# Optimization experiments

Measured on AMD Instinct MI355X. Metric: run time of the kernel, lower is better.

The kernel has to match this reference:

```python
"""One inference step (1 layer) of a hybrid decoder: parallel short gated convolution + mLSTM
matrix memory branches merged by per-channel sigmoid gates, then a squared-ReLU MLP, with
DeepNorm post-LayerNorm residuals. One set of weights serves two request groups.

Inputs:
  x_prompt    (BATCH, SEQ, D_MODEL)        new sequences, positions 0..SEQ-1
  x_sample    (DEC_BATCH, DEC_SEQ, D_MODEL) new tokens at positions PAST_LEN..PAST_LEN+DEC_SEQ-1
  state_conv  (DEPTH, DEC_BATCH, CONV_W-1, D_CONV)    last 2 rows of the conv input C*(W_h x)
  state_C     (DEPTH, DEC_BATCH, N_HEADS, D_HEAD, D_HEAD) stabilised mLSTM matrix memory (k x v)
  state_n     (DEPTH, DEC_BATCH, N_HEADS, D_HEAD)     stabilised mLSTM normaliser vector
  state_m     (DEPTH, DEC_BATCH, N_HEADS)             mLSTM running-max stabiliser
  weights with leading DEPTH axis (see setup_inputs).
Output tuple:
  (y_prompt (BATCH,SEQ,D_MODEL), y_sample (DEC_BATCH,DEC_SEQ,D_MODEL),
   conv_prompt (DEPTH,BATCH,CONV_W-1,D_CONV), conv_sample (DEPTH,DEC_BATCH,CONV_W-1,D_CONV),
   C_prompt (DEPTH,BATCH,N_HEADS,D_HEAD,D_HEAD), C_sample (DEPTH,DEC_BATCH,N_HEADS,D_HEAD,D_HEAD),
   n_prompt (DEPTH,BATCH,N_HEADS,D_HEAD), n_sample (DEPTH,DEC_BATCH,N_HEADS,D_HEAD),
   m_prompt (DEPTH,BATCH,N_HEADS), m_sample (DEPTH,DEC_BATCH,N_HEADS))
"""
import jax, jax.numpy as jnp
from jax import lax

D_MODEL = 1024
BATCH = 8
SEQ = 2048
DEPTH = 1
DEC_BATCH = 128
DEC_SEQ = 4

D_CONV = D_MODEL
CONV_W = 3
N_HEADS = 4
D_HEAD = D_MODEL // N_HEADS
D_MLSTM = N_HEADS * D_HEAD
D_FF = 4 * D_MODEL
CHUNK = 128
LN_EPS = 1e-5
ALPHA = (2.0 * DEPTH) ** 0.25
BETA = (8.0 * DEPTH) ** -0.25
F_BIAS_LO = 3.0
F_BIAS_HI = 6.0
D_IN = 3 * D_CONV + 4 * D_MLSTM + 2 * N_HEADS + 2 * D_MODEL


def _split_points():
    sizes = (D_CONV, D_CONV, D_CONV, D_MLSTM, D_MLSTM, D_MLSTM, D_MLSTM,
             N_HEADS, N_HEADS, D_MODEL, D_MODEL)
    pts, acc = [], 0
    for s in sizes[:-1]:
        acc += s
        pts.append(acc)
    return pts


def layer_norm(x, g, b):
    xf = x.astype(jnp.float32)
    mu = jnp.mean(xf, axis=-1, keepdims=True)
    xc = xf - mu
    var = jnp.mean(xc * xc, axis=-1, keepdims=True)
    y = xc * lax.rsqrt(var + LN_EPS) * g.astype(jnp.float32) + b.astype(jnp.float32)
    return y.astype(x.dtype)


def short_conv(u, buf, w):
    """Causal depthwise conv of width CONV_W. u (B,T,Dc), buf (B,CONV_W-1,Dc), w (CONV_W,Dc)."""
    T = u.shape[1]
    up = jnp.concatenate([buf.astype(u.dtype), u], axis=1)
    y = up[:, 0:T] * w[0]
    for j in range(1, CONV_W):
        y = y + up[:, j:j + T] * w[j]
    return y, up[:, -(CONV_W - 1):]


def mlstm_chunkwise(q, k, v, logi, logf, C0, n0, m0, chunk):
    """Exact per-token mLSTM in chunkwise-parallel form with running-max stabiliser.
    q,k,v (B,T,H,D) f32; logi, logf (B,T,H) f32; C0 (B,H,D,D); n0 (B,H,D); m0 (B,H).
    Returns h (B,T,H,D) and final (C, n, m) in stabilised form."""
    Bsz, T, H, D = q.shape
    nc = T // chunk
    L = chunk

    def to_chunks(a):
        return a.reshape(Bsz, nc, L, H, D).transpose(1, 0, 3, 2, 4)

    def g_chunks(a):
        return a.reshape(Bsz, nc, L, H).transpose(1, 0, 3, 2)

    mask = jnp.tril(jnp.ones((L, L), dtype=bool))

    def step(carry, xs):
        C, n, m = carry
        qc, kc, vc, ic, fc = xs
        b = jnp.cumsum(fc, axis=-1)
        inter = b + m[..., None]
        Dm = b[..., :, None] - b[..., None, :] + ic[..., None, :]
        Dm = jnp.where(mask, Dm, -jnp.inf)
        m_t = jnp.maximum(inter, jnp.max(Dm, axis=-1))
        w_inter = jnp.exp(inter - m_t)
        S = jnp.einsum('bhtd,bhsd->bhts', qc, kc) * jnp.exp(Dm - m_t[..., None])
        num = (w_inter[..., None] * jnp.einsum('bhtd,bhdv->bhtv', qc, C)
               + jnp.einsum('bhts,bhsv->bhtv', S, vc))
        den = w_inter * jnp.einsum('bhtd,bhd->bht', qc, n) + jnp.sum(S, axis=-1)
        h = num / jnp.maximum(jnp.abs(den), jnp.exp(-m_t))[..., None]
        m_new = m_t[..., -1]
        decay = jnp.exp(b[..., -1] + m - m_new)
        ws = jnp.exp(ic + b[..., -1:] - b - m_new[..., None])
        C_new = decay[..., None, None] * C + jnp.einsum('bhs,bhsd,bhsv->bhdv', ws, kc, vc)
        n_new = decay[..., None] * n + jnp.einsum('bhs,bhsd->bhd', ws, kc)
        return (C_new, n_new, m_new), h

    (C, n, m), hs = lax.scan(step, (C0, n0, m0),
                             (to_chunks(q), to_chunks(k), to_chunks(v), g_chunks(logi), g_chunks(logf)))
    h = hs.transpose(1, 0, 3, 2, 4).reshape(Bsz, T, H, D)
    return h, C, n, m


def hybrid_layer(x, conv_buf, C0, n0, m0, chunk, w_in, b_gate, conv_w, w_conv_out, mh_g,
                 w_m_out, w_o, ln1_g, ln1_b, w_ff1, w_ff2, ln2_g, ln2_b):
    Bsz, T, _ = x.shape
    f32 = jnp.float32
    z = x @ w_in
    (bg, cg, hc, q, k, v, o, ig, fg, gc, gm) = jnp.split(z, _split_points(), axis=-1)
    conv, new_buf = short_conv(cg * hc, conv_buf, conv_w)
    y_conv = (bg * conv) @ w_conv_out
    qf = q.reshape(Bsz, T, N_HEADS, D_HEAD).astype(f32)
    kf = k.reshape(Bsz, T, N_HEADS, D_HEAD).astype(f32) * (D_HEAD ** -0.5)
    vf = v.reshape(Bsz, T, N_HEADS, D_HEAD).astype(f32)
    bgf = b_gate.astype(f32)
    logi = ig.astype(f32) + bgf[:N_HEADS]
    logf = jax.nn.log_sigmoid(fg.astype(f32) + bgf[N_HEADS:])
    h, C, n, m = mlstm_chunkwise(qf, kf, vf, logi, logf, C0.astype(f32), n0.astype(f32),
                                 m0.astype(f32), chunk)
    mu = jnp.mean(h, axis=-1, keepdims=True)
    hc_ = h - mu
    h = hc_ * lax.rsqrt(jnp.mean(hc_ * hc_, axis=-1, keepdims=True) + LN_EPS)
    h = h.reshape(Bsz, T, D_MLSTM) * mh_g.astype(f32) * jax.nn.sigmoid(o.astype(f32))
    y_m = h.astype(x.dtype) @ w_m_out
    merged = jax.nn.sigmoid(gc) * y_conv + jax.nn.sigmoid(gm) * y_m
    x1 = layer_norm(ALPHA * x + merged @ w_o, ln1_g, ln1_b)
    hid = jnp.square(jax.nn.relu(x1 @ w_ff1))
    x2 = layer_norm(ALPHA * x1 + hid @ w_ff2, ln2_g, ln2_b)
    dt = x.dtype
    return x2, new_buf.astype(dt), C.astype(dt), n.astype(dt), m.astype(dt)


def setup_inputs(seed: int = 0) -> dict:
    key = jax.random.key(seed)
    ks = jax.random.split(key, 24)
    nrm = lambda kk, shape, s: jax.random.normal(kk, shape, jnp.float32) * s
    f_bias = jnp.linspace(F_BIAS_LO, F_BIAS_HI, N_HEADS, dtype=jnp.float32)
    b_gate = jnp.concatenate([
        nrm(ks[9], (DEPTH, N_HEADS), 0.1),
        f_bias[None, :] + nrm(ks[10], (DEPTH, N_HEADS), 0.1)], axis=-1)
    return {
        "x_prompt": nrm(ks[0], (BATCH, SEQ, D_MODEL), 1.0),
        "x_sample": nrm(ks[1], (DEC_BATCH, DEC_SEQ, D_MODEL), 1.0),
        "state_conv": nrm(ks[2], (DEPTH, DEC_BATCH, CONV_W - 1, D_CONV), 1.0),
        "state_C": nrm(ks[3], (DEPTH, DEC_BATCH, N_HEADS, D_HEAD, D_HEAD), 0.1),
        "state_n": nrm(ks[4], (DEPTH, DEC_BATCH, N_HEADS, D_HEAD), 0.1),
        "state_m": 1.0 + nrm(ks[5], (DEPTH, DEC_BATCH, N_HEADS), 0.5),
        "w_in": nrm(ks[6], (DEPTH, D_MODEL, D_IN), D_MODEL ** -0.5),
        "b_gate": b_gate,
        "conv_w": nrm(ks[7], (DEPTH, CONV_W, D_CONV), CONV_W ** -0.5),
        "w_conv_out": nrm(ks[8], (DEPTH, D_CONV, D_MODEL), BETA * D_CONV ** -0.5),
        "mh_g": 1.0 + nrm(ks[11], (DEPTH, D_MLSTM), 0.02),
        "w_m_out": nrm(ks[12], (DEPTH, D_MLSTM, D_MODEL), BETA * D_MLSTM ** -0.5),
        "w_o": nrm(ks[13], (DEPTH, D_MODEL, D_MODEL), BETA * D_MODEL ** -0.5),
        "ln1_g": 1.0 + nrm(ks[14], (DEPTH, D_MODEL), 0.02),
        "ln1_b": nrm(ks[15], (DEPTH, D_MODEL), 0.02),
        "w_ff1": nrm(ks[16], (DEPTH, D_MODEL, D_FF), BETA * D_MODEL ** -0.5),
        "w_ff2": nrm(ks[17], (DEPTH, D_FF, D_MODEL), BETA * D_FF ** -0.5),
        "ln2_g": 1.0 + nrm(ks[18], (DEPTH, D_MODEL), 0.02),
        "ln2_b": nrm(ks[19], (DEPTH, D_MODEL), 0.02),
    }


def reference(x_prompt, x_sample, state_conv, state_C, state_n, state_m, w_in, b_gate, conv_w,
              w_conv_out, mh_g, w_m_out, w_o, ln1_g, ln1_b, w_ff1, w_ff2, ln2_g, ln2_b):
    dt = x_prompt.dtype
    chunk_p = CHUNK if SEQ % CHUNK == 0 else SEQ
    xp, xs = x_prompt, x_sample
    cp_l, cs_l, Cp_l, Cs_l, np_l, ns_l, mp_l, ms_l = [], [], [], [], [], [], [], []
    for l in range(DEPTH):
        params = (w_in[l], b_gate[l], conv_w[l], w_conv_out[l], mh_g[l], w_m_out[l], w_o[l],
                  ln1_g[l], ln1_b[l], w_ff1[l], w_ff2[l], ln2_g[l], ln2_b[l])
        xp, cp, Cp, np_, mp = hybrid_layer(
            xp, jnp.zeros((BATCH, CONV_W - 1, D_CONV), dt),
            jnp.zeros((BATCH, N_HEADS, D_HEAD, D_HEAD), jnp.float32),
            jnp.zeros((BATCH, N_HEADS, D_HEAD), jnp.float32),
            jnp.zeros((BATCH, N_HEADS), jnp.float32), chunk_p, *params)
        xs, cs, Cs, ns, ms = hybrid_layer(
            xs, state_conv[l], state_C[l], state_n[l], state_m[l], DEC_SEQ, *params)
        cp_l.append(cp); cs_l.append(cs); Cp_l.append(Cp); Cs_l.append(Cs)
        np_l.append(np_); ns_l.append(ns); mp_l.append(mp); ms_l.append(ms)
    return (xp, xs, jnp.stack(cp_l), jnp.stack(cs_l), jnp.stack(Cp_l), jnp.stack(Cs_l),
            jnp.stack(np_l), jnp.stack(ns_l), jnp.stack(mp_l), jnp.stack(ms_l))
```

## Files before the change

kernel.hip:

```cpp
#include <hip/hip_runtime.h>
#include <hip/hip_cooperative_groups.h>
#include <cstdio>
namespace cg = cooperative_groups;

#ifndef PHMASK
#define PHMASK 1023
#endif
#ifndef MK_MULTI
#define MK_MULTI 0
#endif

#define LAS __attribute__((address_space(3)))
typedef unsigned short bf16_t;
typedef short bf16x8 __attribute__((ext_vector_type(8)));
typedef float f32x4 __attribute__((ext_vector_type(4)));
typedef float f32x2 __attribute__((ext_vector_type(2)));
typedef unsigned u32x4 __attribute__((ext_vector_type(4)));
typedef unsigned u32x2 __attribute__((ext_vector_type(2)));

constexpr int DM = 1024, NPROMPT = 8 * 2048, NSAMPLE = 128 * 4, NTOK = NPROMPT + NSAMPLE;
constexpr int SEQ = 2048, NH = 4, DH = 256, DFF = 4096, DIN = 9224, NZ = 9216, ZC = 5120;
constexpr float ALPHA = 1.189207115002721f;
constexpr float LN_EPS = 1e-5f;
constexpr int Z_BG = 0, Z_U = 1024, Z_O = 2048, Z_GC = 3072, Z_GM = 4096;
// ... 404 lines not shown
    const int b = bh >> 2, h = bh & 3, j0 = vs * 32;
    LAS bf16_t* Ksh = (LAS bf16_t*)(lds + L_KSH); LAS bf16_t* CTsh = (LAS bf16_t*)(lds + L_CT); LAS bf16_t* VTsh = (LAS bf16_t*)(lds + L_VT); LAS bf16_t* VWsh = (LAS bf16_t*)(lds + L_VW);
    LAS float* sA = (LAS float*)(lds + L_SC); LAS float* sG = sA + 128; LAS float* sB = sG + 128;
    const bf16_t* QH = (const bf16_t*)(p.ws + WS_QKV) + (size_t)bh * SEQ * 256; const bf16_t* KH = QH + (size_t)NTOK * DM; const bf16_t* VH = KH + (size_t)NTOK * DM;
    const float* G = (const float*)(p.ws + WS_G) + (size_t)b * SEQ * 8; bf16_t* H = (bf16_t*)(p.ws + WS_H);
    for (int e = tid; e < 48 * KS_LD / 2; e += 512) ((LAS unsigned*)CTsh)[e] = 0u;
    for (int e = tid; e < 16 * VT_LD; e += 512) { const int rr = e / VT_LD; VTsh[32 * VT_LD + e] = rr == 0 ? (bf16_t)0x3F80 : (bf16_t)0; VWsh[32 * VT_LD + e] = 0; }
    f32x4 Cacc[2][3];
#pragma unroll
    for (int db = 0; db < 2; ++db)
#pragma unroll
        for (int jb = 0; jb < 3; ++jb) Cacc[db][jb] = (f32x4){0.f, 0.f, 0.f, 0.f};
    float m_prev = 0.f;
    const int vs_s = tid >> 2, vs_q = tid & 3;
    u32x4 kp[8]; u32x4 vp; bf16x8 qf[8]; float gi0 = 0.f, gf0 = 0.f, gi1 = 0.f, gf1 = 0.f;
#pragma unroll
    for (int i = 0; i < 8; ++i) kp[i] = *(const u32x4*)(KH + (size_t)(i * 512 + tid) * 8);
    vp = *(const u32x4*)(VH + (size_t)vs_s * 256 + j0 + vs_q * 8);
#pragma unroll
    for (int kk = 0; kk < 8; ++kk) qf[kk] = *(const bf16x8*)(QH + (size_t)(16 * wid + li) * 256 + kk * 32 + kg * 8);
    if (wid == 0) { gi0 = G[(size_t)lane * 8 + h]; gf0 = G[(size_t)lane * 8 + 4 + h]; gi1 = G[(size_t)(64 + lane) * 8 + h]; gf1 = G[(size_t)(64 + lane) * 8 + 4 + h]; }
    for (int c = 0; c < 16; ++c) {
        const int t0 = c * 128, tn = (c < 15 ? c + 1 : c) * 128;
        if (wid == 0) {
            float b0 = gf0, b1 = gf1;
#pragma unroll
            for (int o = 1; o < 64; o <<= 1) { const float x0 = __shfl_up(b0, o), x1 = __shfl_up(b1, o); if (lane >= o) { b0 += x0; b1 += x1; } }
            b1 += __shfl(b0, 63);
            const float a0 = gi0 - b0, a1 = gi1 - b1;
            float p0 = a0, p1 = a1;
#pragma unroll
            for (int o = 1; o < 64; o <<= 1) { const float x0 = __shfl_up(p0, o), x1 = __shfl_up(p1, o); if (lane >= o) { p0 = fmaxf(p0, x0); p1 = fmaxf(p1, x1); } }
            p1 = fmaxf(p1, __shfl(p0, 63));
            sA[lane] = a0; sA[64 + lane] = a1; sG[lane] = fmaxf(m_prev, p0); sG[64 + lane] = fmaxf(m_prev, p1); sB[lane] = b0; sB[64 + lane] = b1;
            gi0 = G[(size_t)(tn + lane) * 8 + h]; gf0 = G[(size_t)(tn + lane) * 8 + 4 + h]; gi1 = G[(size_t)(tn + 64 + lane) * 8 + h]; gf1 = G[(size_t)(tn + 64 + lane) * 8 + 4 + h];
        }
        __syncthreads();
        const float g_last = sG[127], b_last = sB[127];
#pragma unroll
        for (int i = 0; i < 8; ++i) { const int pc = i * 512 + tid, row = pc >> 5, c8 = pc & 31; *(LAS u32x4*)(Ksh + row * KS_LD + c8 * 8) = kp[i]; }
        {
            const float wsv = __expf(sA[vs_s] - g_last);
            const unsigned vw[4] = {vp.x, vp.y, vp.z, vp.w};
#pragma unroll
            for (int e = 0; e < 4; ++e) { const int j = vs_q * 8 + 2 * e; const float lo = bf_lo(vw[e]), hi = bf_hi(vw[e]);
                VTsh[j * VT_LD + vs_s] = (bf16_t)(vw[e] & 0xffff); VTsh[(j + 1) * VT_LD + vs_s] = (bf16_t)(vw[e] >> 16);
                const unsigned sw = cvt_pk_bf16(lo * wsv, hi * wsv);
                VWsh[j * VT_LD + vs_s] = (bf16_t)(sw & 0xffff); VWsh[(j + 1) * VT_LD + vs_s] = (bf16_t)(sw >> 16); }
            if (vs_q == 0) VWsh[32 * VT_LD + vs_s] = (bf16_t)(cvt_pk_bf16(wsv, 0.f) & 0xffff);
        }
#pragma unroll
        for (int i = 0; i < 8; ++i) kp[i] = *(const u32x4*)(KH + (size_t)tn * 256 + (size_t)(i * 512 + tid) * 8);
        vp = *(const u32x4*)(VH + (size_t)(tn + vs_s) * 256 + j0 + vs_q * 8);
        __syncthreads();
        {
            const int t_loc = 16 * wid + li;
            const float g_t = sG[t_loc], b_t = sB[t_loc];
            f32x4 ST[8];
#pragma unroll
            for (int sb = 0; sb < 8; ++sb) ST[sb] = (f32x4){0.f, 0.f, 0.f, 0.f};
#pragma unroll
            for (int kk = 0; kk < 8; ++kk) {
#pragma unroll
                for (int hf = 0; hf < 2; ++hf) {
                    bf16x8 kf[4];
#pragma unroll
                    for (int sb = 0; sb < 4; ++sb) kf[sb] = *(const LAS bf16x8*)(Ksh + ((hf * 4 + sb) * 16 + li) * KS_LD + kk * 32 + kg * 8);
#pragma unroll
                    for (int sb = 0; sb < 4; ++sb) ST[hf * 4 + sb] = __builtin_amdgcn_mfma_f32_16x16x32_bf16(kf[sb], qf[kk], ST[hf * 4 + sb], 0, 0, 0);
                }
            }
#pragma unroll
            for (int sb = 0; sb < 8; ++sb) { const f32x4 av = *(const LAS f32x4*)(sA + sb * 16 + kg * 4);
#pragma unroll
                for (int r = 0; r < 4; ++r) { const float wgt = __expf(av[r] - g_t); const bool ok = (sb * 16 + kg * 4 + r) <= t_loc; ST[sb][r] = ok ? ST[sb][r] * wgt : 0.f; } }
            f32x4 nt[3], it[3];
#pragma unroll
            for (int jb = 0; jb < 3; ++jb) { nt[jb] = (f32x4){0.f, 0.f, 0.f, 0.f}; it[jb] = (f32x4){0.f, 0.f, 0.f, 0.f}; }
#pragma unroll
            for (int k2 = 0; k2 < 4; ++k2) {
                u32x4 pw; pw.x = cvt_pk_bf16(ST[2 * k2][0], ST[2 * k2][1]); pw.y = cvt_pk_bf16(ST[2 * k2][2], ST[2 * k2][3]);
                pw.z = cvt_pk_bf16(ST[2 * k2 + 1][0], ST[2 * k2 + 1][1]); pw.w = cvt_pk_bf16(ST[2 * k2 + 1][2], ST[2 * k2 + 1][3]);
                bf16x8 pf; __builtin_memcpy(&pf, &pw, 16);
#pragma unroll
                for (int jb = 0; jb < 3; ++jb) { const LAS bf16_t* vr = VTsh + (jb * 16 + li) * VT_LD + k2 * 32 + kg * 4;
                    u32x4 vw4; const u32x2 lo = *(const LAS u32x2*)vr, hi = *(const LAS u32x2*)(vr + 16); vw4.x = lo.x; vw4.y = lo.y; vw4.z = hi.x; vw4.w = hi.y;
                    bf16x8 vf; __builtin_memcpy(&vf, &vw4, 16);
                    nt[jb] = __builtin_amdgcn_mfma_f32_16x16x32_bf16(vf, pf, nt[jb], 0, 0, 0); } }
#pragma unroll
            for (int kk = 0; kk < 8; ++kk)
#pragma unroll
                for (int jb = 0; jb < 3; ++jb) { const bf16x8 cf = *(const LAS bf16x8*)(CTsh + (jb * 16 + li) * KS_LD + kk * 32 + kg * 8);
                    it[jb] = __builtin_amdgcn_mfma_f32_16x16x32_bf16(cf, qf[kk], it[jb], 0, 0, 0); }
#pragma unroll
            for (int kk = 0; kk < 8; ++kk) qf[kk] = *(const bf16x8*)(QH + (size_t)(tn + 16 * wid + li) * 256 + kk * 32 + kg * 8);
            const float w_int = __expf(m_prev - g_t);
#pragma unroll
            for (int jb = 0; jb < 3; ++jb) nt[jb] = nt[jb] + it[jb] * w_int;
            const float den = __shfl(nt[2][0], li);
            const float rden = 1.0f / fmaxf(fabsf(den), __expf(-(b_t + g_t)));
#pragma unroll
            for (int jb = 0; jb < 2; ++jb) { u32x2 w; w.x = cvt_pk_bf16(nt[jb][0] * rden, nt[jb][1] * rden); w.y = cvt_pk_bf16(nt[jb][2] * rden, nt[jb][3] * rden);
                *(u32x2*)(H + (size_t)(b * SEQ + t0 + t_loc) * DM + h * 256 + j0 + jb * 16 + kg * 4) = w; }
        }
        __syncthreads();
        {
            const float decay = __expf(m_prev - g_last);
#pragma unroll
            for (int db = 0; db < 2; ++db)
#pragma unroll
                for (int jb = 0; jb < 3; ++jb) Cacc[db][jb] = Cacc[db][jb] * decay;
            u32x2 kt2[2][4][2];
            {
                const unsigned tb = (unsigned)(uintptr_t)(lds + L_KSH) + (unsigned)(((kg * 8 + (li >> 2)) * KS_LD + (2 * wid) * 16 + 4 * (li & 3)) * 2);
#pragma unroll
                for (int db = 0; db < 2; ++db)
#pragma unroll
                    for (int k2 = 0; k2 < 4; ++k2)
#pragma unroll
                        for (int hf = 0; hf < 2; ++hf)
                            asm volatile("ds_read_b64_tr_b16 %0, %1 offset:%2" : "=&v"(kt2[db][k2][hf]) : "v"(tb), "i"(((k2 * 32 + hf * 4) * KS_LD + db * 16) * 2) : "memory");
#pragma unroll
                for (int db = 0; db < 2; ++db)
                    asm volatile("s_waitcnt lgkmcnt(0)" : "+v"(kt2[db][0][0]), "+v"(kt2[db][0][1]), "+v"(kt2[db][1][0]), "+v"(kt2[db][1][1]), "+v"(kt2[db][2][0]), "+v"(kt2[db][2][1]), "+v"(kt2[db][3][0]), "+v"(kt2[db][3][1]) :: "memory");
            }
#pragma unroll
            for (int k2 = 0; k2 < 4; ++k2)
#pragma unroll
                for (int jb = 0; jb < 3; ++jb) { const bf16x8 vf = *(const LAS bf16x8*)(VWsh + (jb * 16 + li) * VT_LD + k2 * 32 + kg * 8);
#pragma unroll
                    for (int db = 0; db < 2; ++db) { u32x4 kw; kw.x = kt2[db][k2][0].x; kw.y = kt2[db][k2][0].y; kw.z = kt2[db][k2][1].x; kw.w = kt2[db][k2][1].y; bf16x8 kf8; __builtin_memcpy(&kf8, &kw, 16);
                        Cacc[db][jb] = __builtin_amdgcn_mfma_f32_16x16x32_bf16(kf8, vf, Cacc[db][jb], 0, 0, 0); } }
#pragma unroll
            for (int db = 0; db < 2; ++db)
#pragma unroll
                for (int jb = 0; jb < 3; ++jb) { u32x2 w; w.x = cvt_pk_bf16(Cacc[db][jb][0], Cacc[db][jb][1]); w.y = cvt_pk_bf16(Cacc[db][jb][2], Cacc[db][jb][3]);
                    *(LAS u32x2*)(CTsh + (jb * 16 + li) * KS_LD + (2 * wid + db) * 16 + kg * 4) = w; }
            m_prev = b_last + g_last;
        }
    }
#pragma unroll
    for (int db = 0; db < 2; ++db) { const int d0 = (2 * wid + db) * 16 + kg * 4;
#pragma unroll
        for (int jb = 0; jb < 2; ++jb)
#pragma unroll
            for (int r = 0; r < 4; ++r) p.out[O_CP + ((size_t)(bh * 256 + d0 + r)) * 256 + j0 + jb * 16 + li] = Cacc[db][jb][r];
        if (vs == 0 && li == 0) {
#pragma unroll
            for (int r = 0; r < 4; ++r) p.out[O_NP + (size_t)bh * 256 + d0 + r] = Cacc[db][2][r]; } }
    if (vs == 0 && tid == 0) p.out[O_MP + bh] = m_prev;
    __syncthreads();
}

__device__ __forceinline__ void mlstm_sample_item(const Params& p, LAS unsigned char* lds, int item) {
    const int tid = threadIdx.x, bs = item >> 2, h = item & 3, tok0 = NPROMPT + bs * 4;
    LAS float* sq = (LAS float*)lds; LAS float* sk = sq + 1024; LAS float* sv = sk + 1024; LAS float* sn0 = sv + 1024; LAS float* sdot = sn0 + 256; LAS float* sc = sdot + 32; LAS float* sred = sc + 64;
    const bf16_t* QS = (const bf16_t*)(p.ws + WS_QKV) + ((size_t)HM_SAMPLE0 + (size_t)item * 4) * 256;
    const float* G = (const float*)(p.ws + WS_G); bf16_t* H = (bf16_t*)(p.ws + WS_H);
    const int c4 = tid & 63, rw = tid >> 6, col = c4 * 4;
    const float* C0 = p.sC + (size_t)item * 65536 + (size_t)(rw * 32) * 256 + col; float* C1 = p.out + O_CS + (size_t)item * 65536 + (size_t)(rw * 32) * 256 + col;
    f32x4 cv[8];
#pragma unroll
    for (int j = 0; j < 8; ++j) cv[j] = __builtin_nontemporal_load((const f32x4*)(C0 + j * 256));
    for (int e = tid; e < 3072; e += 512) { const int which = e >> 10, idx = e & 1023; sq[e] = bf2f(QS[(size_t)which * NTOK * DM + idx]); }
    if (tid < 256) sn0[tid] = p.sn[(size_t)item * 256 + tid];
    __syncthreads();
    {
        const int id = tid >> 4, part = tid & 15;
        if (id < 20) { const LAS float* va = id < 16 ? sq + (id >> 2) * 256 : sq + (id - 16) * 256; const LAS float* vb = id < 16 ? sk + (id & 3) * 256 : sn0;
            float s = 0.f;
#pragma unroll
            for (int e = 0; e < 16; ++e) s += va[part * 16 + e] * vb[part * 16 + e];
            s += __shfl_xor(s, 8); s += __shfl_xor(s, 4); s += __shfl_xor(s, 2); s += __shfl_xor(s, 1);
            if (part == 0) sdot[id] = s; }
    }
    __syncthreads();
    if (tid == 0) {
        const float m0 = p.sm[item];
        float li_[4], lf_[4], bb[4], aa[4], gg[4];
#pragma unroll
        for (int s = 0; s < 4; ++s) { li_[s] = G[(size_t)(tok0 + s) * 8 + h]; lf_[s] = G[(size_t)(tok0 + s) * 8 + 4 + h]; }
        float cum = 0.f, pm = m0;
#pragma unroll
        for (int s = 0; s < 4; ++s) { cum += lf_[s]; bb[s] = cum; aa[s] = li_[s] - cum; pm = fmaxf(pm, aa[s]); gg[s] = pm; }
#pragma unroll
        for (int t = 0; t < 4; ++t) { const float wi = __expf(m0 - gg[t]); float den = wi * sdot[16 + t];
#pragma unroll
            for (int s = 0; s < 4; ++s) { const float S = s <= t ? sdot[t * 4 + s] * __expf(aa[s] - gg[t]) : 0.f; sc[16 + t * 4 + s] = S; den += S; }
            sc[t] = wi; sc[12 + t] = 1.0f / fmaxf(fabsf(den), __expf(-(bb[t] + gg[t]))); }
#pragma unroll
        for (int s = 0; s < 4; ++s) sc[4 + s] = __expf(aa[s] - gg[3]);
        sc[8] = __expf(m0 - gg[3]); sc[9] = bb[3] + gg[3];
    }
    __syncthreads();
    const float decay = sc[8]; const float ws0 = sc[4], ws1 = sc[5], ws2 = sc[6], ws3 = sc[7];
    const f32x4 v0 = *(const LAS f32x4*)(sv + col), v1 = *(const LAS f32x4*)(sv + 256 + col), v2 = *(const LAS f32x4*)(sv + 512 + col), v3 = *(const LAS f32x4*)(sv + 768 + col);
    f32x4 a0 = {0.f, 0.f, 0.f, 0.f}, a1 = a0, a2 = a0, a3 = a0;
#pragma unroll
    for (int rb = 0; rb < 4; ++rb) {
        f32x4 cn[8];
        if (rb < 3) {
#pragma unroll
            for (int j = 0; j < 8; ++j) cn[j] = __builtin_nontemporal_load((const f32x4*)(C0 + ((rb + 1) * 8 + j) * 256));
        }
#pragma unroll
        for (int j = 0; j < 8; ++j) { const int d = rw * 32 + rb * 8 + j; const f32x4 x = cv[j];
            a0 += x * sq[d]; a1 += x * sq[256 + d]; a2 += x * sq[512 + d]; a3 += x * sq[768 + d];
            const f32x4 y = x * decay + v0 * (ws0 * sk[d]) + v1 * (ws1 * sk[256 + d]) + v2 * (ws2 * sk[512 + d]) + v3 * (ws3 * sk[768 + d]);
            __builtin_nontemporal_store(y, (f32x4*)(C1 + (rb * 8 + j) * 256)); }
        if (rb < 3) {
#pragma unroll
            for (int j = 0; j < 8; ++j) cv[j] = cn[j];
        }
    }
    *(LAS f32x4*)(sred + (rw * 4 + 0) * 256 + col) = a0; *(LAS f32x4*)(sred + (rw * 4 + 1) * 256 + col) = a1; *(LAS f32x4*)(sred + (rw * 4 + 2) * 256 + col) = a2; *(LAS f32x4*)(sred + (rw * 4 + 3) * 256 + col) = a3;
    __syncthreads();
#pragma unroll
    for (int e = 0; e < 2; ++e) { const int o = tid + 512 * e, t = o >> 8, cx = o & 255;
        float inter = 0.f;
#pragma unroll
        for (int w = 0; w < 8; ++w) inter += sred[(w * 4 + t) * 256 + cx];
        float num = sc[t] * inter;
#pragma unroll
        for (int s = 0; s < 4; ++s) num += sc[16 + t * 4 + s] * sv[s * 256 + cx];
        H[(size_t)(tok0 + t) * DM + h * 256 + cx] = (bf16_t)(cvt_pk_bf16(num * sc[12 + t], 0.f) & 0xffff); }
    if (tid < 256) p.out[O_NS + (size_t)item * 256 + tid] = decay * sn0[tid] + ws0 * sk[tid] + ws1 * sk[256 + tid] + ws2 * sk[512 + tid] + ws3 * sk[768 + tid];
    if (tid == 0) p.out[O_MS + item] = sc[9];
    __syncthreads();
}

__device__ __forceinline__ void conv_unit(const Params& p, const bf16_t* Z, bf16_t* AC, int r, int ch, const float (&cw)[24], u32x4 uw, u32x4 bw, u32x4 w1, u32x4 w2) {
    float u0[8], u1[8], u2[8], bg[8];
    const unsigned uu[4] = {uw.x, uw.y, uw.z, uw.w}, bb[4] = {bw.x, bw.y, bw.z, bw.w}, q1[4] = {w1.x, w1.y, w1.z, w1.w}, q2[4] = {w2.x, w2.y, w2.z, w2.w};
#pragma unroll
    for (int e = 0; e < 4; ++e) { u2[2 * e] = bf_lo(uu[e]); u2[2 * e + 1] = bf_hi(uu[e]); bg[2 * e] = bf_lo(bb[e]); bg[2 * e + 1] = bf_hi(bb[e]);
        u1[2 * e] = bf_lo(q1[e]); u1[2 * e + 1] = bf_hi(q1[e]); u0[2 * e] = bf_lo(q2[e]); u0[2 * e + 1] = bf_hi(q2[e]); }
    const bool prompt = r < NPROMPT; const int t = prompt ? (r & 2047) : ((r - NPROMPT) & 3); const int bs = (r - NPROMPT) >> 2;
    if (t < 1) { if (prompt) {
#pragma unroll
            for (int e = 0; e < 8; ++e) u1[e] = 0.f; }
        else { const float* sp = p.sconv + ((size_t)bs * 2 + 1) * DM + ch;
#pragma unroll
            for (int e = 0; e < 8; ++e) u1[e] = sp[e]; } }
    if (t < 2) { if (prompt) {
#pragma unroll
            for (int e = 0; e < 8; ++e) u0[e] = 0.f; }
        else { const float* sp = p.sconv + ((size_t)bs * 2 + t) * DM + ch;
#pragma unroll
            for (int e = 0; e < 8; ++e) u0[e] = sp[e]; } }
    float o[8];
#pragma unroll
    for (int e = 0; e < 8; ++e) o[e] = bg[e] * (cw[e] * u0[e] + cw[8 + e] * u1[e] + cw[16 + e] * u2[e]);
    u32x4 w; w.x = cvt_pk_bf16(o[0], o[1]); w.y = cvt_pk_bf16(o[2], o[3]); w.z = cvt_pk_bf16(o[4], o[5]); w.w = cvt_pk_bf16(o[6], o[7]);
    *(u32x4*)(AC + (size_t)r * DM + ch) = w;
    float* so = nullptr;
    if (prompt) { if (t >= SEQ - 2) so = p.out + O_CONVP + ((size_t)(r >> 11) * 2 + (t - (SEQ - 2))) * DM + ch; }
    else if (t >= 2) so = p.out + O_CONVS + ((size_t)bs * 2 + (t - 2)) * DM + ch;
    if (so) {
#pragma unroll
        for (int e = 0; e < 8; ++e) so[e] = u2[e]; }
}
__device__ __forceinline__ void conv_items(const Params& p) {
    const bf16_t* Z = (const bf16_t*)(p.ws + WS_Z); bf16_t* AC = (bf16_t*)(p.ws + WS_AC);
    const int gt = blockIdx.x * 512 + threadIdx.x, NG = gridDim.x * 512;
    const int ch = (gt & 127) * 8, r0 = gt >> 7, rstep = NG >> 7;
    float cw[24];
#pragma unroll
    for (int e = 0; e < 8; ++e) { cw[e] = p.conv_w[ch + e]; cw[8 + e] = p.conv_w[DM + ch + e]; cw[16 + e] = p.conv_w[2 * DM + ch + e]; }
    for (int rb = r0; rb < NTOK; rb += 4 * rstep) {
        u32x4 uw[4], bw[4], w1[4], w2[4];
#pragma unroll
        for (int j = 0; j < 4; ++j) { const int r = rb + j * rstep; if (r < NTOK) { const int r1 = r >= 1 ? r - 1 : r, r2 = r >= 2 ? r - 2 : r;
            uw[j] = *(const u32x4*)(Z + (size_t)r * ZC + Z_U + ch); bw[j] = *(const u32x4*)(Z + (size_t)r * ZC + Z_BG + ch);
            w1[j] = *(const u32x4*)(Z + (size_t)r1 * ZC + Z_U + ch); w2[j] = *(const u32x4*)(Z + (size_t)r2 * ZC + Z_U + ch); } }
#pragma unroll
        for (int j = 0; j < 4; ++j) { const int r = rb + j * rstep; if (r < NTOK) conv_unit(p, Z, AC, r, ch, cw, uw[j], bw[j], w1[j], w2[j]); }
    }
}

__device__ __forceinline__ void hn_items(const Params& p, int wblk, int nwblk) {
    const bf16_t* Z = (const bf16_t*)(p.ws + WS_Z); const bf16_t* H = (const bf16_t*)(p.ws + WS_H); bf16_t* HN = (bf16_t*)(p.ws + WS_HN);
    const int lane = threadIdx.x & 63, gw = wblk * 8 + (threadIdx.x >> 6), NGW = nwblk * 8, c0 = lane * 16;
    f32x4 mg[4];
#pragma unroll
    for (int j = 0; j < 4; ++j) mg[j] = *(const f32x4*)(p.mh_g + c0 + 4 * j);
    for (int r = gw; r < NTOK; r += NGW) {
        const u32x4 h0 = *(const u32x4*)(H + (size_t)r * DM + c0), h1 = *(const u32x4*)(H + (size_t)r * DM + c0 + 8);
        const u32x4 o0 = *(const u32x4*)(Z + (size_t)r * ZC + Z_O + c0), o1 = *(const u32x4*)(Z + (size_t)r * ZC + Z_O + c0 + 8);
        const unsigned hw[8] = {h0.x, h0.y, h0.z, h0.w, h1.x, h1.y, h1.z, h1.w}, ow[8] = {o0.x, o0.y, o0.z, o0.w, o1.x, o1.y, o1.z, o1.w};
        float v[16]; float s = 0.f;
#pragma unroll
        for (int e = 0; e < 8; ++e) { v[2 * e] = bf_lo(hw[e]); v[2 * e + 1] = bf_hi(hw[e]); s += v[2 * e] + v[2 * e + 1]; }
        s += __shfl_xor(s, 1); s += __shfl_xor(s, 2); s += __shfl_xor(s, 4); s += __shfl_xor(s, 8);
        const float mean = s * (1.0f / 256.0f); float q = 0.f;
#pragma unroll
        for (int e = 0; e < 16; ++e) { v[e] -= mean; q += v[e] * v[e]; }
        q += __shfl_xor(q, 1); q += __shfl_xor(q, 2); q += __shfl_xor(q, 4); q += __shfl_xor(q, 8);
        const float rstd = 1.0f / sqrtf(q * (1.0f / 256.0f) + LN_EPS);
        unsigned ww[8];
#pragma unroll
        for (int e = 0; e < 8; ++e) { const float g0 = mg[(2 * e) >> 2][(2 * e) & 3], g1 = mg[(2 * e + 1) >> 2][(2 * e + 1) & 3];
            ww[e] = cvt_pk_bf16(v[2 * e] * rstd * g0 * bf_lo(ow[e]), v[2 * e + 1] * rstd * g1 * bf_hi(ow[e])); }
        u32x4 w0, w1; w0.x = ww[0]; w0.y = ww[1]; w0.z = ww[2]; w0.w = ww[3]; w1.x = ww[4]; w1.y = ww[5]; w1.z = ww[6]; w1.w = ww[7];
        *(u32x4*)(HN + (size_t)r * DM + c0) = w0; *(u32x4*)(HN + (size_t)r * DM + c0 + 8) = w1;
    }
}

template <bool OUT_F32>
__device__ __forceinline__ void ln_rows(const bf16_t* R, const float* gam, const float* bet, void* out, const float* SL, int NS, const float* xs, const bf16_t* X1) {
    const int lane = threadIdx.x & 63, gw = blockIdx.x * 8 + (threadIdx.x >> 6), NGW = gridDim.x * 8;
    f32x4 gv[4], bv[4];
#pragma unroll
    for (int j = 0; j < 4; ++j) { gv[j] = *(const f32x4*)(gam + j * 256 + lane * 4); bv[j] = *(const f32x4*)(bet + j * 256 + lane * 4); }
    for (int r = gw; r < NTOK; r += NGW) {
        f32x4 v[4]; float s = 0.f;
        if (r < NPROMPT) {
#pragma unroll
            for (int j = 0; j < 4; ++j) { const u32x2 w = *(const u32x2*)(R + (size_t)r * DM + j * 256 + lane * 4); v[j] = (f32x4){bf_lo(w.x), bf_hi(w.x), bf_lo(w.y), bf_hi(w.y)}; }
        } else {
            const int rs = r - NPROMPT;
#pragma unroll
            for (int j = 0; j < 4; ++j) { const int cc = j * 256 + lane * 4;
                if (xs) v[j] = *(const f32x4*)(xs + (size_t)rs * DM + cc) * ALPHA;
                else { const u32x2 w = *(const u32x2*)(X1 + (size_t)r * DM + cc); v[j] = (f32x4){bf_lo(w.x), bf_hi(w.x), bf_lo(w.y), bf_hi(w.y)} * ALPHA; }
                for (int k = 0; k < NS; ++k) v[j] += *(const f32x4*)(SL + ((size_t)k * NSAMPLE + rs) * DM + cc); }
        }
#pragma unroll
        for (int j = 0; j < 4; ++j) s += (v[j][0] + v[j][1]) + (v[j][2] + v[j][3]);
        const float mean = wave_sum(s) * (1.0f / DM); float q = 0.f;
#pragma unroll
        for (int j = 0; j < 4; ++j) { v[j] = v[j] - mean; q += (v[j][0] * v[j][0] + v[j][1] * v[j][1]) + (v[j][2] * v[j][2] + v[j][3] * v[j][3]); }
        const float rstd = 1.0f / sqrtf(wave_sum(q) * (1.0f / DM) + LN_EPS);
#pragma unroll
        for (int j = 0; j < 4; ++j) { const f32x4 y = v[j] * rstd * gv[j] + bv[j];
            if (OUT_F32) *(f32x4*)((float*)out + (size_t)r * DM + j * 256 + lane * 4) = y;
            else { u32x2 w; w.x = cvt_pk_bf16(y[0], y[1]); w.y = cvt_pk_bf16(y[2], y[3]); *(u32x2*)((bf16_t*)out + (size_t)r * DM + j * 256 + lane * 4) = w; } }
    }
}

__global__ void __launch_bounds__(512, 2) mega(Params p) {
    extern __shared__ __attribute__((aligned(16))) unsigned char shm_raw[];
    LAS unsigned char* lds = (LAS unsigned char*)shm_raw;
    const int G = gridDim.x, c = blockIdx.x;
    unsigned char* ws = p.ws;
    volatile LAS unsigned* xst = (volatile LAS unsigned*)(lds + 131072);
    if (threadIdx.x == 0) { xst[0] = 0u; xst[1] = 0u; }
    __syncthreads();
    const XcdBarrier xb = xcd_barrier_post((unsigned*)(ws + WS_BAR), xst);
    if (p.ph_hi > 64) cg::this_grid().sync();
#if MK_MULTI
#define PH_SYNC(k)
#else
#define PH_SYNC(k) do { if (p.ph_lo <= (k) && (k) + 1 < p.ph_hi) xcd_barrier(xb); } while (0)
#endif
#define PH_ON(k) (((PHMASK >> (k)) & 1) && p.ph_lo <= (k) && (k) < p.ph_hi)
#ifndef REPMASK
#define REPMASK 0
#endif
    if (PH_ON(0)) phase0(p, lds);
    PH_SYNC(0);
    if (PH_ON(1)) { pg8::StaticOrder S; S.init(NTOK, NZ, DM, G, c); pg8::Gemm g{(const bf16_t*)(ws + WS_XB), (const bf16_t*)(ws + WS_WIN), NTOK, NZ, DM};
        EpiZ E{(bf16_t*)(ws + WS_Z), (bf16_t*)(ws + WS_QKV), (bf16_t*)(ws + WS_KT)}; pg8::gemm_phase(lds, g, S, E);
        if (G == 256 && c >= 72) weight_items(p, lds, WI_IN, WI_ALL, (c - 72) * 8 + (threadIdx.x >> 6), (256 - 72) * 8); }
    PH_SYNC(1);
    if (PH_ON(2)) {
        const bool sample_first = ((c >> 6) & 1) != 0;
        if (sample_first) { for (int it = c; it < 512; it += G) mlstm_sample_item(p, lds, it); }
        for (int it = c; it < 256; it += G) { const int xcd = it & 7, idx = it >> 3; mlstm_prompt_item(p, lds, xcd * 4 + (idx >> 3), idx & 7); }
        if (!sample_first) { for (int it = c; it < 512; it += G) mlstm_sample_item(p, lds, it); }
        conv_items(p);
    }
    PH_SYNC(2);
    if (PH_ON(3)) {
        const int extra = (264 > G && 264 < 2 * G) ? 264 - G : 0;
        pg8::StaticOrder S; S.init(NTOK, DM, DM, G, c); pg8::Gemm g{(const bf16_t*)(ws + WS_AC), (const bf16_t*)(ws + WS_WC), NTOK, DM, DM};
        EpiGate E{(bf16_t*)(ws + WS_XB), nullptr, (const bf16_t*)(ws + WS_Z), Z_GC, 0}; pg8::gemm_phase(lds, g, S, E);
        if (c >= extra) hn_items(p, c - extra, G - extra); }
    PH_SYNC(3);
    if (PH_ON(4)) { pg8::StaticOrder S; S.init(NTOK, DM, DM, G, c); pg8::Gemm g{(const bf16_t*)(ws + WS_HN), (const bf16_t*)(ws + WS_WM), NTOK, DM, DM};
        EpiGate E{(bf16_t*)(ws + WS_AC), (const bf16_t*)(ws + WS_XB), (const bf16_t*)(ws + WS_Z), Z_GM, 1}; pg8::gemm_phase(lds, g, S, E); }
    PH_SYNC(4);
    if (PH_ON(5)) { pg8::SplitOrder S; S.init(DM, 4, G, c); pg8::Gemm g{(const bf16_t*)(ws + WS_AC), (const bf16_t*)(ws + WS_WO), NTOK, DM, DM};
        EpiResX E{(bf16_t*)(ws + WS_R), p.xp, p.xs, (float*)(ws + WS_KT)}; pg8::gemm_phase(lds, g, S, E); }
    PH_SYNC(5);
    if (PH_ON(6)) ln_rows<false>((const bf16_t*)(ws + WS_R), p.ln1g, p.ln1b, ws + WS_H, (const float*)(ws + WS_KT), 4, p.xs, nullptr);
    PH_SYNC(6);
    if (PH_ON(7)) { pg8::StaticOrder S; S.init(NTOK, DFF, DM, G, c); pg8::Gemm g{(const bf16_t*)(ws + WS_H), (const bf16_t*)(ws + WS_W1), NTOK, DFF, DM};
        EpiHid E{(bf16_t*)(ws + WS_HID)}; pg8::gemm_phase(lds, g, S, E); }
    PH_SYNC(7);
    if (PH_ON(8)) { pg8::SplitOrder S; S.init(DFF, 16, G, c); pg8::Gemm g{(const bf16_t*)(ws + WS_HID), (const bf16_t*)(ws + WS_W2), NTOK, DM, DFF};
        EpiResB E{(bf16_t*)(ws + WS_R), (const bf16_t*)(ws + WS_H), (float*)(ws + WS_KT)}; pg8::gemm_phase(lds, g, S, E); }
    PH_SYNC(8);
    if (PH_ON(9)) ln_rows<true>((const bf16_t*)(ws + WS_R), p.ln2g, p.ln2b, p.out + O_Y, (const float*)(ws + WS_KT), 16, nullptr, (const bf16_t*)(ws + WS_H));
#if MK_MULTI
    if (p.ph_lo == 11) { for (int it = c; it < 512; it += G) mlstm_sample_item(p, lds, it); }
    if (p.ph_lo == 12) conv_items(p);
    if (p.ph_lo == 10) { for (int it = c; it < 256; it += G) { const int xcd = it & 7, idx = it >> 3; mlstm_prompt_item(p, lds, xcd * 4 + (idx >> 3), idx & 7); } }
#endif
}

extern "C" void kernel_launch(void* const* d_in, const int* in_sizes, int n_in, void* d_out, int out_size, void* d_ws, size_t ws_size, hipStream_t stream) {
    static int grid = 0;
    if (grid == 0) {
        if (n_in != 19 || ws_size < WS_END) { fprintf(stderr, "kernel_launch: unexpected inputs (n_in %d, ws %zu, need %zu)\n", n_in, ws_size, (size_t)WS_END); grid = -1; return; }
        int dev = 0, cus = 0, per_cu = 0;
        hipGetDevice(&dev); hipDeviceGetAttribute(&cus, hipDeviceAttributeMultiprocessorCount, dev);
        hipFuncSetAttribute((const void*)mega, hipFuncAttributeMaxDynamicSharedMemorySize, LDS_BYTES);
        hipOccupancyMaxActiveBlocksPerMultiprocessor(&per_cu, (const void*)mega, 512, LDS_BYTES);
        if (per_cu < 1 || cus < 1) { fprintf(stderr, "kernel_launch: occupancy query says %d blocks/CU on %d CUs\n", per_cu, cus); grid = -1; return; }
        grid = cus;
    }
    if (grid < 0) return;
    Params p{};
    const float** f = (const float**)&p;
    for (int i = 0; i < 19; ++i) f[i] = (const float*)d_in[i];
    p.out = (float*)d_out; p.ws = (unsigned char*)d_ws;
#if MK_MULTI
    for (int ph = 0; ph < 10; ++ph) for (int rep = 0; rep < ((REPMASK >> ph) & 1) + 1; ++rep) { p.ph_lo = ph; p.ph_hi = ph + 1; hipLaunchKernelGGL(mega, dim3(grid), dim3(512), LDS_BYTES, stream, p); }
#ifdef EXTRA_PH
    { p.ph_lo = EXTRA_PH; p.ph_hi = EXTRA_PH + 1; hipLaunchKernelGGL(mega, dim3(grid), dim3(512), LDS_BYTES, stream, p); }
#endif
#else
    p.ph_lo = 0; p.ph_hi = 10;
    if (hipMemsetAsync((char*)d_ws + WS_BAR, 0, 16384, stream) != hipSuccess) { fprintf(stderr, "memset failed\n"); return; }
    void* args[] = {&p};
    hipError_t e = hipLaunchCooperativeKernel((const void*)mega, dim3(grid), dim3(512), args, LDS_BYTES, stream);
    if (e != hipSuccess) fprintf(stderr, "cooperative launch failed: %s (grid %d)\n", hipGetErrorString(e), grid);
#endif
}
```

Baseline: 1.148 ms.

## Defer sample mLSTM state update into idle slots of later GEMM phases

Splits the decode mLSTM item so that phase 2 computes only the readout, leaving the matrix-memory update for later. The 128 MB read-modify-write of C, the new mLSTM_sample_upd, is spread across spare blocks in the phase 3, 4 and 7 GEMM phases. This takes memory-bound work off the critical mLSTM phase and overlaps it with compute-bound GEMMs. The cost is that the C state is read twice, and the GEMM blocks sharing those phases may slow down. The MK_MULTI path now skips the C store.

After: 1.142 ms. No clear change (-0.5%).

```diff
diff --git a/kernel.hip b/kernel.hip
--- a/kernel.hip
+++ b/kernel.hip
@@ -580,6 +580,7 @@
     __syncthreads();
 }
 
+template <bool UPD>
 __device__ __forceinline__ void mlstm_sample_item(const Params& p, LAS unsigned char* lds, int item) {
     const int tid = threadIdx.x, bs = item >> 2, h = item & 3, tok0 = NPROMPT + bs * 4;
     LAS float* sq = (LAS float*)lds; LAS float* sk = sq + 1024; LAS float* sv = sk + 1024; LAS float* sn0 = sv + 1024; LAS float* sdot = sn0 + 256; LAS float* sc = sdot + 32; LAS float* sred = sc + 64;
@@ -635,7 +636,7 @@
         for (int j = 0; j < 8; ++j) { const int d = rw * 32 + rb * 8 + j; const f32x4 x = cv[j];
             a0 += x * sq[d]; a1 += x * sq[256 + d]; a2 += x * sq[512 + d]; a3 += x * sq[768 + d];
             const f32x4 y = x * decay + v0 * (ws0 * sk[d]) + v1 * (ws1 * sk[256 + d]) + v2 * (ws2 * sk[512 + d]) + v3 * (ws3 * sk[768 + d]);
-            __builtin_nontemporal_store(y, (f32x4*)(C1 + (rb * 8 + j) * 256)); }
+            if (UPD) __builtin_nontemporal_store(y, (f32x4*)(C1 + (rb * 8 + j) * 256)); }
         if (rb < 3) {
 #pragma unroll
             for (int j = 0; j < 8; ++j) cv[j] = cn[j];
@@ -656,6 +657,50 @@
     if (tid == 0) p.out[O_MS + item] = sc[9];
     __syncthreads();
 }
+
+__device__ __forceinline__ void mlstm_sample_upd(const Params& p, LAS unsigned char* lds, int item) {
+    const int tid = threadIdx.x, bs = item >> 2, h = item & 3, tok0 = NPROMPT + bs * 4;
+    LAS float* sk = (LAS float*)lds; LAS float* sv = sk + 1024; LAS float* sc = sv + 1024;
+    const bf16_t* KS = (const bf16_t*)(p.ws + WS_QKV) + (size_t)NTOK * DM + ((size_t)HM_SAMPLE0 + (size_t)item * 4) * 256;
+    const float* G = (const float*)(p.ws + WS_G);
+    const int c4 = tid & 63, rw = tid >> 6, col = c4 * 4;
+    const float* C0 = p.sC + (size_t)item * 65536 + (size_t)(rw * 32) * 256 + col; float* C1 = p.out + O_CS + (size_t)item * 65536 + (size_t)(rw * 32) * 256 + col;
+    f32x4 cv[8];
+#pragma unroll
+    for (int j = 0; j < 8; ++j) cv[j] = __builtin_nontemporal_load((const f32x4*)(C0 + j * 256));
+    for (int e = tid; e < 2048; e += 512) { const int which = e >> 10, idx = e & 1023; sk[e] = bf2f(KS[(size_t)which * NTOK * DM + idx]); }
+    if (tid == 0) {
+        const float m0 = p.sm[item];
+        float cum = 0.f, pm = m0, aa[4];
+#pragma unroll
+        for (int s = 0; s < 4; ++s) { cum += G[(size_t)(tok0 + s) * 8 + 4 + h]; aa[s] = G[(size_t)(tok0 + s) * 8 + h] - cum; pm = fmaxf(pm, aa[s]); }
+#pragma unroll
+        for (int s = 0; s < 4; ++s) sc[4 + s] = __expf(aa[s] - pm);
+        sc[8] = __expf(m0 - pm);
+    }
+    __syncthreads();
+    const float decay = sc[8]; const float ws0 = sc[4], ws1 = sc[5], ws2 = sc[6], ws3 = sc[7];
+    const f32x4 v0 = *(const LAS f32x4*)(sv + col), v1 = *(const LAS f32x4*)(sv + 256 + col), v2 = *(const LAS f32x4*)(sv + 512 + col), v3 = *(const LAS f32x4*)(sv + 768 + col);
+#pragma unroll
+    for (int rb = 0; rb < 4; ++rb) {
+        f32x4 cn[8];
+        if (rb < 3) {
+#pragma unroll
+            for (int j = 0; j < 8; ++j) cn[j] = __builtin_nontemporal_load((const f32x4*)(C0 + ((rb + 1) * 8 + j) * 256));
+        }
+#pragma unroll
+        for (int j = 0; j < 8; ++j) { const int d = rw * 32 + rb * 8 + j; const f32x4 x = cv[j];
+            const f32x4 y = x * decay + v0 * (ws0 * sk[d]) + v1 * (ws1 * sk[256 + d]) + v2 * (ws2 * sk[512 + d]) + v3 * (ws3 * sk[768 + d]);
+            __builtin_nontemporal_store(y, (f32x4*)(C1 + (rb * 8 + j) * 256)); }
+        if (rb < 3) {
+#pragma unroll
+            for (int j = 0; j < 8; ++j) cv[j] = cn[j];
+        }
+    }
+    __syncthreads();
+}
+__device__ __forceinline__ void upd_slot(const Params& p, LAS unsigned char* lds, int lo, int hi, int wk, int nwk) { for (int it = lo + wk; it < hi; it += nwk) mlstm_sample_upd(p, lds, it); }
+constexpr int UPD_A = 128, UPD_B = 320;
 
 __device__ __forceinline__ void conv_unit(const Params& p, const bf16_t* Z, bf16_t* AC, int r, int ch, const float (&cw)[24], u32x4 uw, u32x4 bw, u32x4 w1, u32x4 w2) {
     float u0[8], u1[8], u2[8], bg[8];
@@ -793,9 +838,9 @@
     PH_SYNC(1);
     if (PH_ON(2)) {
         const bool sample_first = ((c >> 6) & 1) != 0;
-        if (sample_first) { for (int it = c; it < 512; it += G) mlstm_sample_item(p, lds, it); }
+        if (sample_first) { for (int it = c; it < 512; it += G) { if (G == 256) mlstm_sample_item<false>(p, lds, it); else mlstm_sample_item<true>(p, lds, it); } }
         for (int it = c; it < 256; it += G) { const int xcd = it & 7, idx = it >> 3; mlstm_prompt_item(p, lds, xcd * 4 + (idx >> 3), idx & 7); }
-        if (!sample_first) { for (int it = c; it < 512; it += G) mlstm_sample_item(p, lds, it); }
+        if (!sample_first) { for (int it = c; it < 512; it += G) { if (G == 256) mlstm_sample_item<false>(p, lds, it); else mlstm_sample_item<true>(p, lds, it); } }
         conv_items(p);
     }
     PH_SYNC(2);
@@ -803,10 +848,11 @@
         const int extra = (264 > G && 264 < 2 * G) ? 264 - G : 0;
         pg8::StaticOrder S; S.init(NTOK, DM, DM, G, c); pg8::Gemm g{(const bf16_t*)(ws + WS_AC), (const bf16_t*)(ws + WS_WC), NTOK, DM, DM};
         EpiGate E{(bf16_t*)(ws + WS_XB), nullptr, (const bf16_t*)(ws + WS_Z), Z_GC, 0}; pg8::gemm_phase(lds, g, S, E);
-        if (c >= extra) hn_items(p, c - extra, G - extra); }
+        if (c >= extra) { hn_items(p, c - extra, G - extra); if (G == 256) upd_slot(p, lds, 0, UPD_A, c - extra, G - extra); } }
     PH_SYNC(3);
     if (PH_ON(4)) { pg8::StaticOrder S; S.init(NTOK, DM, DM, G, c); pg8::Gemm g{(const bf16_t*)(ws + WS_HN), (const bf16_t*)(ws + WS_WM), NTOK, DM, DM};
-        EpiGate E{(bf16_t*)(ws + WS_AC), (const bf16_t*)(ws + WS_XB), (const bf16_t*)(ws + WS_Z), Z_GM, 1}; pg8::gemm_phase(lds, g, S, E); }
+        EpiGate E{(bf16_t*)(ws + WS_AC), (const bf16_t*)(ws + WS_XB), (const bf16_t*)(ws + WS_Z), Z_GM, 1}; pg8::gemm_phase(lds, g, S, E);
+        if (G == 256 && c >= 8) upd_slot(p, lds, UPD_A, UPD_B, c - 8, 248); }
     PH_SYNC(4);
     if (PH_ON(5)) { pg8::SplitOrder S; S.init(DM, 4, G, c); pg8::Gemm g{(const bf16_t*)(ws + WS_AC), (const bf16_t*)(ws + WS_WO), NTOK, DM, DM};
         EpiResX E{(bf16_t*)(ws + WS_R), p.xp, p.xs, (float*)(ws + WS_KT)}; pg8::gemm_phase(lds, g, S, E); }
@@ -814,14 +860,15 @@
     if (PH_ON(6)) ln_rows<false>((const bf16_t*)(ws + WS_R), p.ln1g, p.ln1b, ws + WS_H, (const float*)(ws + WS_KT), 4, p.xs, nullptr);
     PH_SYNC(6);
     if (PH_ON(7)) { pg8::StaticOrder S; S.init(NTOK, DFF, DM, G, c); pg8::Gemm g{(const bf16_t*)(ws + WS_H), (const bf16_t*)(ws + WS_W1), NTOK, DFF, DM};
-        EpiHid E{(bf16_t*)(ws + WS_HID)}; pg8::gemm_phase(lds, g, S, E); }
+        EpiHid E{(bf16_t*)(ws + WS_HID)}; pg8::gemm_phase(lds, g, S, E);
+        if (G == 256 && c >= 32) upd_slot(p, lds, UPD_B, 512, c - 32, 224); }
     PH_SYNC(7);
     if (PH_ON(8)) { pg8::SplitOrder S; S.init(DFF, 16, G, c); pg8::Gemm g{(const bf16_t*)(ws + WS_HID), (const bf16_t*)(ws + WS_W2), NTOK, DM, DFF};
         EpiResB E{(bf16_t*)(ws + WS_R), (const bf16_t*)(ws + WS_H), (float*)(ws + WS_KT)}; pg8::gemm_phase(lds, g, S, E); }
     PH_SYNC(8);
     if (PH_ON(9)) ln_rows<true>((const bf16_t*)(ws + WS_R), p.ln2g, p.ln2b, p.out + O_Y, (const float*)(ws + WS_KT), 16, nullptr, (const bf16_t*)(ws + WS_H));
 #if MK_MULTI
-    if (p.ph_lo == 11) { for (int it = c; it < 512; it += G) mlstm_sample_item(p, lds, it); }
+    if (p.ph_lo == 11) { for (int it = c; it < 512; it += G) mlstm_sample_item<false>(p, lds, it); }
     if (p.ph_lo == 12) conv_items(p);
     if (p.ph_lo == 10) { for (int it = c; it < 256; it += G) { const int xcd = it & 7, idx = it >> 3; mlstm_prompt_item(p, lds, xcd * 4 + (idx >> 3), idx & 7); } }
 #endif
```
